# Kernel optimization log

Hardware: AMD Instinct MI355X
Metric: run time of the kernel (lower is better)

Reference implementation:

```python
import math
import jax, jax.numpy as jnp
from jax import lax

D_MODEL = 2048
BATCH = 32
SEQ = 256
DEPTH = 4
DEC_BATCH = 4
DEC_SEQ = 2048
PAST_LEN = 512

GRID_W = 64
N_BRANCH = 4
BRANCH_W = D_MODEL // 2
GQA_HEAD_DIM = 128
GQA_Q_HEADS = BRANCH_W // GQA_HEAD_DIM
GQA_KV_HEADS = 2
GQA_GROUP = GQA_Q_HEADS // GQA_KV_HEADS
SSD_INNER = BRANCH_W
SSD_HEAD_DIM = 64
SSD_HEADS = SSD_INNER // SSD_HEAD_DIM
SSD_GROUPS = 2
SSD_STATE = 128
SSD_CONV = 5
SSD_CHUNK = 128
SSD_CONV_CH = SSD_INNER + 2 * SSD_GROUPS * SSD_STATE
MLA_HEADS = 8
MLA_NOPE = 128
MLA_ROPE = 64
MLA_V = BRANCH_W // MLA_HEADS
MLA_Q_LORA = 512
MLA_KV_LORA = 256
S5_WIDTH = BRANCH_W
S5_GROUP_CH = 16
S5_GROUPS = S5_WIDTH // S5_GROUP_CH
S5_STATE = 64
FFN_HIDDEN = -(-8 * D_MODEL // (3 * 256)) * 256
Q_BLOCK = 128
ROPE_THETA = 10000.0
NORM_EPS = 1e-6
IN_SPLITS = (N_BRANCH * D_MODEL, GQA_Q_HEADS * GQA_HEAD_DIM, GQA_KV_HEADS * GQA_HEAD_DIM,
             GQA_KV_HEADS * GQA_HEAD_DIM, SSD_INNER, SSD_CONV_CH, 2 * SSD_HEADS,
             MLA_Q_LORA, MLA_KV_LORA + MLA_ROPE, S5_WIDTH)
IN_COLS = sum(IN_SPLITS)


def rms_norm(x, g):
    xf = x.astype(jnp.float32)
    y = xf * lax.rsqrt(jnp.mean(xf * xf, axis=-1, keepdims=True) + NORM_EPS)
    return (y * g.astype(jnp.float32)).astype(x.dtype)


def axial_rope_tables(seq_len, dim):
    rows = seq_len // GRID_W
    t = jnp.arange(rows * GRID_W)
    row = (t // GRID_W).astype(jnp.float32)
    col = (t % GRID_W).astype(jnp.float32)
    nf = dim // 4
    inv = ROPE_THETA ** (-jnp.arange(nf, dtype=jnp.float32) / nf)
    ang = jnp.stack([row[:, None] * inv, col[:, None] * inv], axis=1)
    return jnp.cos(ang), jnp.sin(ang)


def apply_axial_rope(x, cos, sin):
    shp = x.shape
    xr = x.astype(jnp.float32).reshape(shp[:-1] + (2, 2, shp[-1] // 4))
    x0, x1 = xr[..., 0, :], xr[..., 1, :]
    cs, sn = cos[:, None], sin[:, None]
    out = jnp.stack([x0 * cs - x1 * sn, x0 * sn + x1 * cs], axis=-2)
    return out.reshape(shp).astype(x.dtype)


def block_attention(q, k, v, scale):
    bsz, lq, g, r, dk = q.shape
    dv = v.shape[-1]
    nb = lq // Q_BLOCK
    qb = jnp.moveaxis(q.reshape(bsz, nb, Q_BLOCK, g, r, dk), 1, 0)

    def one_block(qblk):
        s = jnp.einsum('bqgrd,bkgd->bgrqk', qblk, k).astype(jnp.float32) * scale
        p = jax.nn.softmax(s, axis=-1).astype(v.dtype)
        return jnp.einsum('bgrqk,bkge->bqgre', p, v)

    o = lax.map(one_block, qb)
    return jnp.moveaxis(o, 0, 1).reshape(bsz, lq, g, r, dv)


def dwconv_centred(x, w, bias):
    ch = x.shape[-1]
    pad = w.shape[0] // 2
    out = lax.conv_general_dilated(x, w[:, None, :], window_strides=(1,), padding=((pad, pad),),
                                   dimension_numbers=('NWC', 'WIO', 'NWC'), feature_group_count=ch)
    return out + bias


def segsum(x):
    t = x.shape[-1]
    xr = jnp.broadcast_to(x[..., :, None], x.shape + (t,))
    low = jnp.tril(jnp.ones((t, t), dtype=bool), -1)
    cs = jnp.cumsum(jnp.where(low, xr, 0.0), axis=-2)
    return jnp.where(jnp.tril(jnp.ones((t, t), dtype=bool)), cs, -jnp.inf)


def ssd_scan(x, dt, a_head, bm, cm, h0):
    bsz, l, nh, hp = x.shape
    ng, ns = bm.shape[-2:]
    r = nh // ng
    nc = l // SSD_CHUNK
    xs = (x * dt[..., None]).reshape(bsz, nc, SSD_CHUNK, ng, r, hp)
    da = jnp.moveaxis((dt * a_head).reshape(bsz, nc, SSD_CHUNK, ng, r), 2, -1)
    bc = bm.reshape(bsz, nc, SSD_CHUNK, ng, ns)
    cc = cm.reshape(bsz, nc, SSD_CHUNK, ng, ns)
    a_cum = jnp.cumsum(da, axis=-1)
    cb = jnp.einsum('bclgn,bcsgn->bcgls', cc, bc)
    att = cb[:, :, :, None] * jnp.exp(segsum(da))
    y_diag = jnp.einsum('bcgrls,bcsgrp->bclgrp', att, xs)
    decay_states = jnp.exp(a_cum[..., -1:] - a_cum)
    states = jnp.einsum('bcsgn,bcgrs,bcsgrp->bcgrpn', bc, decay_states, xs)
    states = jnp.concatenate([h0.astype(jnp.float32).reshape(bsz, 1, ng, r, hp, ns), states], axis=1)
    chunk_a = jnp.pad(jnp.moveaxis(a_cum[..., -1], 1, -1), ((0, 0), (0, 0), (0, 0), (1, 0)))
    new_states = jnp.einsum('bgrzc,bcgrpn->bzgrpn', jnp.exp(segsum(chunk_a)), states)
    y_off = jnp.einsum('bclgn,bcgrpn,bcgrl->bclgrp', cc, new_states[:, :-1], jnp.exp(a_cum))
    y = (y_diag + y_off).reshape(bsz, l, nh, hp)
    return y, new_states[:, -1].reshape(bsz, nh, hp, ns)


def complex_linear_combine(e1, e2):
    a1r, a1i, b1r, b1i = e1
    a2r, a2i, b2r, b2i = e2
    return (a2r * a1r - a2i * a1i, a2r * a1i + a2i * a1r,
            a2r * b1r - a2i * b1i + b2r, a2r * b1i + a2i * b1r + b2i)


def gqa_mixer(q, k, v, lp, rope, ctx_kv):
    bsz, l, _ = q.shape
    q = rms_norm(q.reshape(bsz, l, GQA_Q_HEADS, GQA_HEAD_DIM), lp['gqa_qn_g'])
    k = rms_norm(k.reshape(bsz, l, GQA_KV_HEADS, GQA_HEAD_DIM), lp['gqa_kn_g'])
    v = v.reshape(bsz, l, GQA_KV_HEADS, GQA_HEAD_DIM)
    own = (k, v)
    if ctx_kv is not None:
        cos, sin = rope
        q = apply_axial_rope(q, cos, sin)
        k = jnp.concatenate([apply_axial_rope(k, cos, sin), ctx_kv[0]], axis=1)
        v = jnp.concatenate([v, ctx_kv[1]], axis=1)
    o = block_attention(q.reshape(bsz, l, GQA_KV_HEADS, GQA_GROUP, GQA_HEAD_DIM), k, v, GQA_HEAD_DIM ** -0.5)
    return o.reshape(bsz, l, GQA_Q_HEADS * GQA_HEAD_DIM), own


def ssd_mixer(z, xbc, dt_raw, lp, h0):
    bsz, l, _ = z.shape
    xbc = jax.nn.silu(dwconv_centred(xbc, lp['ssd_conv_w'], lp['ssd_conv_b']))
    xs, bm, cm = jnp.split(xbc, [SSD_INNER, SSD_INNER + SSD_GROUPS * SSD_STATE], axis=-1)
    xs = xs.reshape(bsz, l, SSD_HEADS, SSD_HEAD_DIM).astype(jnp.float32)
    bm = bm.reshape(bsz, l, SSD_GROUPS, SSD_STATE).astype(jnp.float32)
    cm = cm.reshape(bsz, l, SSD_GROUPS, SSD_STATE).astype(jnp.float32)
    dt = jax.nn.softplus(dt_raw.astype(jnp.float32).reshape(bsz, l, 2, SSD_HEADS)
                         + lp['ssd_dt_bias'].astype(jnp.float32))
    a = -jnp.exp(lp['ssd_a_log'].astype(jnp.float32))
    rev = lambda t: jnp.flip(t, axis=1)
    y_f, h_f = ssd_scan(xs, dt[:, :, 0], a[0], bm, cm, h0[:, 0])
    y_b, h_b = ssd_scan(rev(xs), rev(dt[:, :, 1]), a[1], rev(bm), rev(cm), h0[:, 1])
    y = y_f + rev(y_b) + lp['ssd_d'].astype(jnp.float32)[:, None] * xs
    y = y.reshape(bsz, l, SSD_INNER) * jax.nn.silu(z.astype(jnp.float32))
    return rms_norm(y, lp['ssd_norm_g']).astype(z.dtype), jnp.stack([h_f, h_b], axis=1)


def mla_mixer(qd, kvd, lp, rope, ctx):
    bsz, l, _ = qd.shape
    q = (rms_norm(qd, lp['mla_qn_g']) @ lp['mla_w_uq']).reshape(bsz, l, MLA_HEADS, MLA_NOPE + MLA_ROPE)
    q_nope, q_pe = jnp.split(q, [MLA_NOPE], axis=-1)
    ckv, kpe = jnp.split(kvd, [MLA_KV_LORA], axis=-1)
    ckv = rms_norm(ckv, lp['mla_kvn_g'])
    own = (ckv, kpe)
    if ctx is not None:
        cos, sin = rope
        q_pe = apply_axial_rope(q_pe, cos, sin)
        kpe = apply_axial_rope(kpe[:, :, None, :], cos, sin)[:, :, 0]
        ckv = jnp.concatenate([ckv, ctx[0]], axis=1)
        kpe = jnp.concatenate([kpe, ctx[1]], axis=1)
    lk = ckv.shape[1]
    kv = (ckv @ lp['mla_w_ukv']).reshape(bsz, lk, MLA_HEADS, MLA_NOPE + MLA_V)
    k_nope, v = jnp.split(kv, [MLA_NOPE], axis=-1)
    k = jnp.concatenate([k_nope, jnp.broadcast_to(kpe[:, :, None, :], (bsz, lk, MLA_HEADS, MLA_ROPE))], axis=-1)
    q = jnp.concatenate([q_nope, q_pe], axis=-1)[:, :, :, None, :]
    o = block_attention(q, k, v, (MLA_NOPE + MLA_ROPE) ** -0.5)
    return o.reshape(bsz, l, MLA_HEADS * MLA_V), own


def s5_mixer(u, lp, h0):
    bsz, l, _ = u.shape
    f32 = jnp.float32
    uf = u.astype(f32)
    ug = uf.reshape(bsz, l, S5_GROUPS, S5_GROUP_CH)
    bu_re = jnp.einsum('blgh,gph->lbgp', ug, lp['s5_b_re'].astype(f32))
    bu_im = jnp.einsum('blgh,gph->lbgp', ug, lp['s5_b_im'].astype(f32))
    lam_re = lp['s5_lam_re'].astype(f32)
    lam_im = lp['s5_lam_im'].astype(f32)
    step = jnp.exp(lp['s5_log_step'].astype(f32))[..., None]
    mag = jnp.exp(lam_re * step)
    ab_re = mag * jnp.cos(lam_im * step)
    ab_im = mag * jnp.sin(lam_im * step)
    den = lam_re * lam_re + lam_im * lam_im
    k_re = ((ab_re - 1.0) * lam_re + ab_im * lam_im) / den
    k_im = (ab_im * lam_re - (ab_re - 1.0) * lam_im) / den
    h0 = h0.astype(f32)
    sums_re, sums_im, finals = [], [], []
    for d in range(2):
        b_re = k_re[d] * bu_re - k_im[d] * bu_im
        b_im = k_re[d] * bu_im + k_im[d] * bu_re
        first = 0 if d == 0 else l - 1
        last = l - 1 if d == 0 else 0
        h0_re, h0_im = h0[:, d, 0], h0[:, d, 1]
        b_re = b_re.at[first].add(ab_re[d] * h0_re - ab_im[d] * h0_im)
        b_im = b_im.at[first].add(ab_re[d] * h0_im + ab_im[d] * h0_re)
        a_re = jnp.broadcast_to(ab_re[d], (l, 1, S5_GROUPS, S5_STATE))
        a_im = jnp.broadcast_to(ab_im[d], (l, 1, S5_GROUPS, S5_STATE))
# ... rest of the reference not shown
```

## Files before the change

kernel.hip:

```cpp
#include <hip/hip_runtime.h>
#include <cstdio>
#include <cstdint>
#include <cmath>
#define MK_N_LAUNCHES 1
#define REP_MASK 0u
namespace pg8 {
#define PG8_LAS __attribute__((address_space(3)))
typedef unsigned short bf16_t;
typedef short bf16x8 __attribute__((ext_vector_type(8)));
typedef float f32x4 __attribute__((ext_vector_type(4)));
typedef unsigned u32x4 __attribute__((ext_vector_type(4)));
constexpr int BM = 256, BK = 64, HALF = 128, HTB = HALF * BK * 2  , STAGE_BYTES = 8 * HTB, NXCD = 8, WGM = 8;

__host__ __device__ __forceinline__ int lds_byte(int r, int c) { const int st = (r >> 4) * 2 + (c >> 5), rr = r & 15, cc = c & 31, ob = rr * 64 + cc * 2; return st * 1024 + (ob ^ (((ob >> 9) & 1) << 5)); }
__host__ __device__ __forceinline__ void stage_rc(int b, int& R, int& C) { const int st = b / 1024, sb = b % 1024, swz = sb ^ (((sb >> 9) & 1) << 5); R = (st >> 1) * 16 + swz / 64; C = (st & 1) * 32 + (swz % 64) / 2; }
__host__ __device__ __forceinline__ int perm32(int rho) { const int n = rho >> 4, i = rho & 15; return 8 * (i >> 2) + 4 * n + (i & 3); }

struct Unit { int pm, pn; };
struct Gemm { const bf16_t* A; const bf16_t* Bt; int M, N, K; };

struct StaticOrder {
    int nM, nN, nwg, G, c;
    __host__ __device__ void init(int M, int N, int G_, int c_) { nM = M / BM; nN = N / BM; nwg = nM * nN; G = G_; c = c_; }
    __host__ __device__ bool next(int i, Unit& u) const {
// ... 273 lines not shown
using u32x4  = __attribute__((ext_vector_type(4))) unsigned;
constexpr int NW = 8, QBLK = 32, KVBLK = 64, DV = 128;
constexpr float THR = 8.f;
#ifndef QKT_GRP
#define QKT_GRP 4
#endif
#define ATT_SBAR() __builtin_amdgcn_sched_barrier(0)
template <int DK> struct Cfg {
  static constexpr float SCALE = DK == 128 ? 0.088388347648318440f : 0.072168783648703220f;
  static constexpr int KROW = DK * 2;
  static constexpr int SHM_V = KVBLK * DV * 2, SHM_K = KVBLK * DK * 2;
  static constexpr int SHM = 2 * SHM_V + 2 * SHM_K + NW * 64 * 4;
  static constexpr int NKC = DK / 64;
};
__device__ __forceinline__ int crow(int r, int hi) { return (r & 3) + 8 * (r >> 2) + 4 * hi; }
__device__ __forceinline__ unsigned cvtpk(float lo, float hi) { typedef float f32x2_t_ __attribute__((ext_vector_type(2))); typedef __bf16 bf16x2_t_ __attribute__((ext_vector_type(2))); const f32x2_t_ v_ = {lo, hi}; const bf16x2_t_ b_ = __builtin_convertvector(v_, bf16x2_t_); return __builtin_bit_cast(unsigned, b_); }
template <int DK> __device__ __forceinline__ int kswz(int row, int colB) { return row * (DK * 2) + (colB ^ ((row & 7) << 4)); }

template <int DK> __device__ __forceinline__ void partialSM(f32x16& p0, f32x16& p1, float& m_reg, float& mn, float& alpha) {
  constexpr float SCALE = Cfg<DK>::SCALE; constexpr float C = SCALE * 1.4426950408889634f;
  float pmax = p0[0]; for (int r = 1; r < 16; ++r) pmax = fmaxf(pmax, p0[r]); for (int r = 0; r < 16; ++r) pmax = fmaxf(pmax, p1[r]);
  { auto rr = __builtin_amdgcn_permlane32_swap(__float_as_uint(pmax), __float_as_uint(pmax), false, false);
    pmax = fmaxf(__uint_as_float(rr[0]), __uint_as_float(rr[1])); }
  if (__builtin_expect(__all(pmax - m_reg <= THR / SCALE), 1)) { mn = m_reg; alpha = 1.f; }
  else { mn = fmaxf(m_reg, pmax); alpha = __builtin_amdgcn_exp2f((m_reg - mn) * C); m_reg = mn; }
  float mnC = -mn * C;
  for (int r = 0; r < 16; ++r) p0[r] = fmaf(p0[r], C, mnC); for (int r = 0; r < 16; ++r) p1[r] = fmaf(p1[r], C, mnC);
  for (int r = 0; r < 16; ++r) p0[r] = __builtin_amdgcn_exp2f(p0[r]);
}
__device__ __forceinline__ void finishSM(f32x16& p0, f32x16& p1, float alpha, float& l_reg, bf16x8& pa0, bf16x8& pa1, bf16x8& pa2, bf16x8& pa3) {
  for (int r = 0; r < 16; ++r) p1[r] = __builtin_amdgcn_exp2f(p1[r]);
  float ps = 0; for (int r = 0; r < 16; ++r) ps += p0[r]; for (int r = 0; r < 16; ++r) ps += p1[r];
  { auto rr = __builtin_amdgcn_permlane32_swap(__float_as_uint(ps), __float_as_uint(ps), false, false);
    ps = __uint_as_float(rr[0]) + __uint_as_float(rr[1]); }
  l_reg = l_reg * alpha + ps;
#define ATT_PK4(P, BASE, OUT) do { unsigned a0 = cvtpk(P[BASE + 0], P[BASE + 1]), a1 = cvtpk(P[BASE + 2], P[BASE + 3]);   \
    unsigned b0 = cvtpk(P[BASE + 4], P[BASE + 5]), b1 = cvtpk(P[BASE + 6], P[BASE + 7]);                              \
    auto r0 = __builtin_amdgcn_permlane32_swap(a0, b0, false, false); auto r1 = __builtin_amdgcn_permlane32_swap(a1, b1, false, false); \
    u32x4 w = {r0[0], r1[0], r0[1], r1[1]}; OUT = *reinterpret_cast<bf16x8*>(&w); } while (0)
  ATT_PK4(p0, 0, pa0); ATT_PK4(p0, 8, pa1); ATT_PK4(p1, 0, pa2); ATT_PK4(p1, 8, pa3);
#undef ATT_PK4
}
template <int DK> __device__ __forceinline__ void qkt(f32x16& p0, f32x16& p1, const char* Ks, const bf16x8* qr, int r32, int hi) {
  p0 = f32x16{}; p1 = f32x16{};
#pragma unroll
  for (int d0 = 0; d0 < DK / 16; ++d0) { int cb = (d0 * 16 + hi * 8) * 2;
    bf16x8 b0 = *reinterpret_cast<const bf16x8*>(Ks + kswz<DK>(r32, cb));
    bf16x8 b1 = *reinterpret_cast<const bf16x8*>(Ks + kswz<DK>(32 + r32, cb));
    const bf16x8 q = qr[d0];
    p0 = __builtin_amdgcn_mfma_f32_32x32x16_bf16(b0, q, p0, 0, 0, 0);
    p1 = __builtin_amdgcn_mfma_f32_32x32x16_bf16(b1, q, p1, 0, 0, 0);
  }
}
__device__ __forceinline__ int v_st(int k, int c) { const int kk = (k & ~0xC) | ((k & 4) << 1) | ((k & 8) >> 1); return ((kk >> 3) * 4 + (c >> 5)) * 512 + ((kk & 7) * 32 + (c & 31)) * 2; }
__device__ __forceinline__ int v_rd_base(int lane) { return ((lane & 3) << 3) | (((lane >> 2) & 3) << 6) | (((lane >> 4) & 1) << 5) | (((lane >> 5) & 1) << 8); }
constexpr int v_rd_off(int d0, int ks, int half) { return d0 * 512 + ks * 4096 + half * 2048; }
template <int OFF> __device__ __forceinline__ s16x4 tr_read(int vb) {
  s16x4 r; asm volatile("ds_read_b64_tr_b16 %0, %1 offset:%2" : "=&v"(r) : "v"(vb), "i"(OFF) : "memory"); return r;
}
template <int D0> __device__ __forceinline__ void pv_one(f32x16& od, int vb, bf16x8 pa0, bf16x8 pa1, bf16x8 pa2, bf16x8 pa3) {
  const s16x4 l0 = tr_read<v_rd_off(D0, 0, 0)>(vb), h0 = tr_read<v_rd_off(D0, 0, 1)>(vb), l1 = tr_read<v_rd_off(D0, 1, 0)>(vb), h1 = tr_read<v_rd_off(D0, 1, 1)>(vb);
  const s16x4 l2 = tr_read<v_rd_off(D0, 2, 0)>(vb), h2 = tr_read<v_rd_off(D0, 2, 1)>(vb), l3 = tr_read<v_rd_off(D0, 3, 0)>(vb), h3 = tr_read<v_rd_off(D0, 3, 1)>(vb);
  asm volatile("s_waitcnt lgkmcnt(0)" ::: "memory"); ATT_SBAR();
#define ATT_PK(L, H) (bf16x8){L[0], L[1], L[2], L[3], H[0], H[1], H[2], H[3]}
  od = __builtin_amdgcn_mfma_f32_32x32x16_bf16(pa0, ATT_PK(l0, h0), od, 0, 0, 0);
  od = __builtin_amdgcn_mfma_f32_32x32x16_bf16(pa1, ATT_PK(l1, h1), od, 0, 0, 0);
  od = __builtin_amdgcn_mfma_f32_32x32x16_bf16(pa2, ATT_PK(l2, h2), od, 0, 0, 0);
  od = __builtin_amdgcn_mfma_f32_32x32x16_bf16(pa3, ATT_PK(l3, h3), od, 0, 0, 0);
#undef ATT_PK
}
__device__ __forceinline__ void pv_d0(f32x16* o, int vb, bf16x8 pa0, bf16x8 pa1, bf16x8 pa2, bf16x8 pa3) {
  pv_one<0>(o[0], vb, pa0, pa1, pa2, pa3); pv_one<1>(o[1], vb, pa0, pa1, pa2, pa3); pv_one<2>(o[2], vb, pa0, pa1, pa2, pa3); pv_one<3>(o[3], vb, pa0, pa1, pa2, pa3);
}
template <int DK, int SDEPTH, int ldq, int ldk, int ldv, int ldo>
__device__ __forceinline__ void attn_body(const unsigned short* __restrict__ Qb, const unsigned short* __restrict__ Kh, const unsigned short* __restrict__ Vh,
                                          unsigned short* __restrict__ Ob, int seq, char* lds) {
  using C_ = Cfg<DK>; constexpr int SHM_V = C_::SHM_V, SHM_K = C_::SHM_K, NKC = C_::NKC, CPR = DK / 8;
  int tid_ = threadIdx.x; asm volatile("" : "+v"(tid_));
  const int tid = tid_, wid = tid >> 6, lane = tid & 63, r32 = lane & 31, hi = lane >> 5;
  char* V_lds = lds; char* K_lds = lds + 2 * SHM_V;
  float* ws = (float*)(lds + 2 * SHM_V + 2 * SHM_K) + wid * 64; float* li_l = ws; float* al_l = ws + 32;
  float m_reg = -1e30f, l_reg = 0; f32x16 o[4] = {}; bf16x8 qr[DK / 16];
  const unsigned short* Qw = Qb + (long)(wid * QBLK + r32) * ldq + hi * 8;
#pragma unroll
  for (int d0 = 0; d0 < DK / 16; ++d0) qr[d0] = *reinterpret_cast<const bf16x8*>(Qw + d0 * 16);
  const int sr = tid >> 4, sc = (tid & 15) * 8, vst0 = v_st(sr, sc), vst1 = v_st(32 + sr, sc);
  unsigned kgo[NKC], klo[NKC];
#pragma unroll
  for (int i = 0; i < NKC; ++i) { const int c = tid + 512 * i, kr_ = c / CPR, kc_ = (c % CPR) * 8; kgo[i] = (unsigned)(kr_ * ldk + kc_) * 2u; klo[i] = (unsigned)kswz<DK>(kr_, kc_ * 2); }
  const unsigned vgo0 = (unsigned)(sr * ldv + sc) * 2u, vgo1 = (unsigned)((32 + sr) * ldv + sc) * 2u;
  const int vb0 = (int)(uintptr_t)V_lds + v_rd_base(lane);
  struct { bf16x8 vs0, vs1; bf16x8 ks[NKC]; } sr_[SDEPTH];
#define ATT_SLOAD(i, k0) do { const char* _vt = (const char*)Vh + (size_t)(k0) * (ldv * 2); const char* _kt = (const char*)Kh + (size_t)(k0) * (ldk * 2); \
    sr_[i].vs0 = *reinterpret_cast<const bf16x8*>(_vt + vgo0); sr_[i].vs1 = *reinterpret_cast<const bf16x8*>(_vt + vgo1); \
    _Pragma("unroll") for (int _c = 0; _c < NKC; ++_c) sr_[i].ks[_c] = *reinterpret_cast<const bf16x8*>(_kt + kgo[_c]); } while (0)
#define ATT_SWRITE(b, i) do { *(bf16x8*)(V_lds + (b) * SHM_V + vst0) = sr_[i].vs0; *(bf16x8*)(V_lds + (b) * SHM_V + vst1) = sr_[i].vs1; \
    _Pragma("unroll") for (int _c = 0; _c < NKC; ++_c) *(bf16x8*)(K_lds + (b) * SHM_K + klo[_c]) = sr_[i].ks[_c]; } while (0)
#define ATT_SWAIT() do { if constexpr (SDEPTH == 2) asm volatile("s_waitcnt vmcnt(%0)" :: "n"(2 + NKC) : "memory"); else asm volatile("s_waitcnt vmcnt(0)" ::: "memory"); } while (0)
#define ATT_RESC(a) do { if (__any((a) < 1.f)) { if (hi == 0) al_l[r32] = (a); asm volatile("s_waitcnt lgkmcnt(0)" ::: "memory"); \
    for (int d = 0; d < 4; ++d) for (int r = 0; r < 16; ++r) o[d][r] *= al_l[crow(r, hi)]; } } while (0)
  f32x16 pA0, pA1, pB0, pB1; float mnA, mnB, alA, alB; bf16x8 pa0, pa1, pa2, pa3; const int NT = seq / KVBLK;
  constexpr int SE = 0, SO = SDEPTH - 1;
  ATT_SLOAD(SE, 0); asm volatile("s_waitcnt vmcnt(0)" ::: "memory"); ATT_SWRITE(0, SE); __syncthreads();
  qkt<DK>(pA0, pA1, K_lds, qr, r32, hi); partialSM<DK>(pA0, pA1, m_reg, mnA, alA);
  ATT_SLOAD(SO, KVBLK); if constexpr (SDEPTH == 2) { if (2 < NT) ATT_SLOAD(SE, 2 * KVBLK); }
  ATT_SWAIT(); ATT_SWRITE(1, SO); __syncthreads();
// ... 7 lines not shown
    ATT_SBAR(); qkt<DK>(pA0, pA1, K_lds, qr, r32, hi);
    finishSM(pB0, pB1, alB, l_reg, pa0, pa1, pa2, pa3); ATT_SBAR();
    if (SDEPTH == 1 || j + 3 < NT) ATT_SLOAD(SE, (j + 1 + SDEPTH) * KVBLK); ATT_SBAR();
    pv_d0(o, vb0 + SHM_V, pa0, pa1, pa2, pa3); partialSM<DK>(pA0, pA1, m_reg, mnA, alA);
    __syncthreads(); if (SDEPTH == 1 || j + 3 < NT) ATT_SWAIT(); else asm volatile("s_waitcnt vmcnt(0)" ::: "memory"); ATT_SWRITE(1, SO);
    ATT_RESC(alA); __syncthreads();
  }
  ATT_SBAR(); qkt<DK>(pB0, pB1, K_lds + SHM_K, qr, r32, hi);
  finishSM(pA0, pA1, alA, l_reg, pa0, pa1, pa2, pa3); ATT_SBAR();
  pv_d0(o, vb0, pa0, pa1, pa2, pa3); partialSM<DK>(pB0, pB1, m_reg, mnB, alB);
  __syncthreads(); ATT_RESC(alB);
  finishSM(pB0, pB1, alB, l_reg, pa0, pa1, pa2, pa3); ATT_SBAR();
  pv_d0(o, vb0 + SHM_V, pa0, pa1, pa2, pa3);
  if (hi == 0) li_l[r32] = l_reg; asm volatile("s_waitcnt lgkmcnt(0)" ::: "memory");
  float rli[16];
#pragma unroll
  for (int r = 0; r < 16; ++r) rli[r] = __builtin_amdgcn_rcpf(li_l[crow(r, hi)]);
  unsigned short* Ow = Ob + (long)(wid * QBLK) * ldo;
#pragma unroll
  for (int r = 0; r < 16; ++r) { int orow = crow(r, hi);
#pragma unroll
    for (int d0 = 0; d0 < 4; ++d0) { const float v = o[d0][r] * rli[r]; unsigned u = __float_as_uint(v); u += 0x7fffu + ((u >> 16) & 1u); Ow[(long)orow * ldo + d0 * 32 + r32] = (unsigned short)(u >> 16); } }
  __syncthreads();
#undef ATT_SLOAD
#undef ATT_SWRITE
#undef ATT_SWAIT
#undef ATT_RESC
}
template <int DK, int ldq, int ldk, int ldv, int ldo, class CV>
__device__ __forceinline__ void attn_body_simple(const unsigned short* __restrict__ Qb, const unsigned short* __restrict__ Kh, const unsigned short* __restrict__ Vh,
                                                 unsigned short* __restrict__ Ob, int seq, char* lds, CV& cv) {
  using C_ = Cfg<DK>; constexpr int SHM_V = C_::SHM_V, SHM_K = C_::SHM_K, NKC = C_::NKC, CPR = DK / 8;
  int tid_ = threadIdx.x; asm volatile("" : "+v"(tid_));
  const int tid = tid_, wid = tid >> 6, lane = tid & 63, r32 = lane & 31, hi = lane >> 5;
  char* V_lds = lds; char* K_lds = lds + 2 * SHM_V;
  float* ws = (float*)(lds + 2 * SHM_V + 2 * SHM_K) + wid * 64; float* li_l = ws; float* al_l = ws + 32;
  float m_reg = -1e30f, l_reg = 0; f32x16 o[4] = {}; bf16x8 qr[DK / 16];
  const unsigned short* Qw = Qb + (long)(wid * QBLK + r32) * ldq + hi * 8;
#pragma unroll
  for (int d0 = 0; d0 < DK / 16; ++d0) qr[d0] = *reinterpret_cast<const bf16x8*>(Qw + d0 * 16);
  const int sr = tid >> 4, sc = (tid & 15) * 8, vst0 = v_st(sr, sc), vst1 = v_st(32 + sr, sc);
  unsigned kgo[NKC], klo[NKC];
#pragma unroll
  for (int i = 0; i < NKC; ++i) { const int c = tid + 512 * i, kr_ = c / CPR, kc_ = (c % CPR) * 8; kgo[i] = (unsigned)(kr_ * ldk + kc_) * 2u; klo[i] = (unsigned)kswz<DK>(kr_, kc_ * 2); }
  const unsigned vgo0 = (unsigned)(sr * ldv + sc) * 2u, vgo1 = (unsigned)((32 + sr) * ldv + sc) * 2u;
  const int vb0 = (int)(uintptr_t)V_lds + v_rd_base(lane);
  bf16x8 vs0, vs1, ks[NKC];
#define ATS_LOAD(k0) do { const char* _vt = (const char*)Vh + (size_t)(k0) * (ldv * 2); const char* _kt = (const char*)Kh + (size_t)(k0) * (ldk * 2); \
    vs0 = *reinterpret_cast<const bf16x8*>(_vt + vgo0); vs1 = *reinterpret_cast<const bf16x8*>(_vt + vgo1); \
    _Pragma("unroll") for (int _c = 0; _c < NKC; ++_c) ks[_c] = *reinterpret_cast<const bf16x8*>(_kt + kgo[_c]); } while (0)
#define ATS_WRITE(b) do { *(bf16x8*)(V_lds + (b) * SHM_V + vst0) = vs0; *(bf16x8*)(V_lds + (b) * SHM_V + vst1) = vs1; \
    _Pragma("unroll") for (int _c = 0; _c < NKC; ++_c) *(bf16x8*)(K_lds + (b) * SHM_K + klo[_c]) = ks[_c]; } while (0)
  const int NT = seq / KVBLK; float cw[32];
#define ATT_STAGE_BAR() do { asm volatile("s_waitcnt lgkmcnt(0)" ::: "memory"); __builtin_amdgcn_s_barrier(); ATT_SBAR(); } while (0)
  const bool lead = wid < 4;
  ATS_LOAD(0); asm volatile("s_waitcnt vmcnt(0)" ::: "memory"); ATS_WRITE(0); __syncthreads();
  if (!lead) ATT_STAGE_BAR();
  for (int j = 0; j < NT; ++j) {
    const int b = j & 1;
    cv.end(cw);
    if (j + 1 < NT) ATS_LOAD((j + 1) * KVBLK);
    if ((j & 1) == 0) cv.begin(cw);
    ATT_STAGE_BAR();
    f32x16 p0, p1; float mn, al; bf16x8 pa0, pa1, pa2, pa3;
    qkt<DK>(p0, p1, K_lds + b * SHM_K, qr, r32, hi);
    ATT_STAGE_BAR();
    partialSM<DK>(p0, p1, m_reg, mn, al);
    if (__any(al < 1.f)) { if (hi == 0) al_l[r32] = al; asm volatile("s_waitcnt lgkmcnt(0)" ::: "memory");
      for (int d = 0; d < 4; ++d) for (int r = 0; r < 16; ++r) o[d][r] *= al_l[crow(r, hi)]; }
    finishSM(p0, p1, al, l_reg, pa0, pa1, pa2, pa3);
    ATT_STAGE_BAR();
    pv_d0(o, vb0 + b * SHM_V, pa0, pa1, pa2, pa3);
    if (j + 1 < NT) { if (cv.pending()) asm volatile("s_waitcnt vmcnt(32)" ::: "memory"); else asm volatile("s_waitcnt vmcnt(0)" ::: "memory"); ATS_WRITE(b ^ 1); }
    ATT_STAGE_BAR();
  }
  if (lead) ATT_STAGE_BAR();
  cv.end(cw);
  if (hi == 0) li_l[r32] = l_reg; asm volatile("s_waitcnt lgkmcnt(0)" ::: "memory");
  float rli[16];
#pragma unroll
  for (int r = 0; r < 16; ++r) rli[r] = __builtin_amdgcn_rcpf(li_l[crow(r, hi)]);
  unsigned short* Ow = Ob + (long)(wid * QBLK) * ldo;
#pragma unroll
  for (int r = 0; r < 16; ++r) { int orow = crow(r, hi);
#pragma unroll
    for (int d0 = 0; d0 < 4; ++d0) { const float v = o[d0][r] * rli[r]; unsigned u = __float_as_uint(v); u += 0x7fffu + ((u >> 16) & 1u); Ow[(long)orow * ldo + d0 * 32 + r32] = (unsigned short)(u >> 16); } }
  __syncthreads();
#undef ATS_LOAD
#undef ATS_WRITE
}
}
namespace ssd {
typedef short bf16x8 __attribute__((ext_vector_type(8)));
typedef short v4i16_t __attribute__((ext_vector_type(4)));
typedef float f32x4 __attribute__((ext_vector_type(4)));
typedef unsigned u32x2v __attribute__((ext_vector_type(2)));
typedef unsigned u32x4v __attribute__((ext_vector_type(4)));
#define SSD_LAS __attribute__((address_space(3)))
constexpr int T = 128, LD_B = 136, LD_X = 72, LD_A = 136, LD_S = 136;
constexpr int OFF_B = 0, OFF_X = OFF_B + T * LD_B * 2, OFF_XW = OFF_X + T * LD_X * 2, OFF_A = OFF_XW + T * LD_X * 2, OFF_S = OFF_A + T * LD_A * 2, OFF_E = OFF_S + 64 * LD_S * 2, OFF_W = OFF_E + 512, OFF_DT = OFF_W + 512, OFF_MISC = OFF_DT + 512, LDS_BYTES = OFF_MISC + 64;
static_assert(LDS_BYTES <= 131072, "ssd LDS");
__device__ __forceinline__ unsigned cvt_pk(float lo, float hi) { typedef float f32x2_t_ __attribute__((ext_vector_type(2))); typedef __bf16 bf16x2_t_ __attribute__((ext_vector_type(2))); const f32x2_t_ v_ = {lo, hi}; const bf16x2_t_ b_ = __builtin_convertvector(v_, bf16x2_t_); return __builtin_bit_cast(unsigned, b_); }
__device__ __forceinline__ bf16x8 tr8(const SSD_LAS unsigned char* p, int rowstride_bytes) {
    const v4i16_t a = __builtin_amdgcn_ds_read_tr16_b64_v4i16((SSD_LAS v4i16_t*)p);
    const v4i16_t b = __builtin_amdgcn_ds_read_tr16_b64_v4i16((SSD_LAS v4i16_t*)(p + 4 * rowstride_bytes));
    return (bf16x8){a[0], a[1], a[2], a[3], b[0], b[1], b[2], b[3]};
}
__device__ __forceinline__ void ssd_unit(SSD_LAS unsigned char* lds, const unsigned short* __restrict__ XBC, const float* __restrict__ DT, unsigned short* __restrict__ Y,
                                         int row0, int nc, int h, int dir, float a_h, const float* __restrict__ h0, float* __restrict__ hout) {
    int tid_ = threadIdx.x; asm volatile("" : "+v"(tid_));
    const int tid = tid_, w = tid >> 6, lane = tid & 63, li = lane & 15, g = lane >> 4, grp = h >> 3;
    SSD_LAS float* Es = (SSD_LAS float*)(lds + OFF_E); SSD_LAS float* Ws = (SSD_LAS float*)(lds + OFF_W); SSD_LAS float* Dts = (SSD_LAS float*)(lds + OFF_DT); SSD_LAS float* Misc = (SSD_LAS float*)(lds + OFF_MISC);
    f32x4 st[4];
#pragma unroll
    for (int pt = 0; pt < 4; ++pt) st[pt] = h0 ? *(const f32x4*)(h0 + (size_t)(16 * pt + li) * 128 + 16 * w + 4 * g) : (f32x4){0.f, 0.f, 0.f, 0.f};
#pragma unroll
    for (int pt = 0; pt < 4; ++pt) { u32x2v pk; pk.x = cvt_pk(st[pt][0], st[pt][1]); pk.y = cvt_pk(st[pt][2], st[pt][3]); *(SSD_LAS u32x2v*)(lds + OFF_S + ((16 * pt + li) * LD_S + 16 * w + 4 * g) * 2) = pk; }
    u32x4v bv[4]; u32x4v xv[2]; float dtv = 0.f;
#define SSD_PREFETCH(tq) do { _Pragma("unroll") for (int i = 0; i < 4; ++i) { const int ch = tid + 512 * i, r = ch >> 4, cc = (ch & 15) * 8; bv[i] = *(const u32x4v*)(XBC + (size_t)((tq) + r) * 1536 + 1024 + grp * 128 + cc); } \
        _Pragma("unroll") for (int i = 0; i < 2; ++i) { const int ch = tid + 512 * i, r = ch >> 3, cc = (ch & 7) * 8; xv[i] = *(const u32x4v*)(XBC + (size_t)((tq) + r) * 1536 + h * 64 + cc); } \
        dtv = DT[(size_t)((tq) + (tid & 127)) * 32 + dir * 16 + h]; } while (0)
    SSD_PREFETCH(row0 + (dir ? nc - 1 : 0) * T);
    for (int ci = 0; ci < nc; ++ci) {
        const int c = dir ? nc - 1 - ci : ci; const int t0 = row0 + c * T;
        bf16x8 cf[4];
#pragma unroll
        for (int k = 0; k < 4; ++k) cf[k] = *(const bf16x8*)(XBC + (size_t)(t0 + 16 * w + li) * 1536 + 1280 + grp * 128 + 32 * k + 8 * g);
        if (tid < 128) {
            const float da = dtv * a_h; float p = da;
// ... 433 lines not shown
            for (int e = 0; e < 8; ++e) x[e] *= rstd * g[e];
            *(u32x4*)(ACKV + kr * 256 + 8 * lane) = pack8f(x);
            if (!lat) { float* o = F.out + O_CKV + orow * 256 + 8 * lane; *(f32x4*)o = (f32x4){x[0], x[1], x[2], x[3]}; *(f32x4*)(o + 4) = (f32x4){x[4], x[5], x[6], x[7]}; } }
          if (lane < 4) { float x0[8], x1[8]; unpack8(ldp0, x0); unpack8(ldp1, x1);
            if (!lat) { float* o = F.out + O_KPE + orow * 64 + axp * 32 + fop; *(f32x4*)o = (f32x4){x0[0], x0[1], x0[2], x0[3]}; *(f32x4*)(o + 4) = (f32x4){x0[4], x0[5], x0[6], x0[7]};
                        *(f32x4*)(o + 16) = (f32x4){x1[0], x1[1], x1[2], x1[3]}; *(f32x4*)(o + 20) = (f32x4){x1[4], x1[5], x1[6], x1[7]}; }
            else { const float2* tp = tC + (axp ? colpos : rowpos) * 16 + fop;
#pragma unroll
                for (int e = 0; e < 8; ++e) { const float2 cs = tp[e]; const float a = x0[e], b = x1[e]; x0[e] = a * cs.x - b * cs.y; x1[e] = a * cs.y + b * cs.x; } }
            const u32x4 w0 = pack8f(x0), w1 = pack8f(x1);
#pragma unroll
            for (int hh = 0; hh < 8; ++hh) { bf16* k = KM + kr * 1536 + hh * 192 + 128 + axp * 32 + fop; *(u32x4*)k = w0; *(u32x4*)(k + 16) = w1; } }
        }
        { const float* cw = F.in[I_CONVW] + (size_t)layer * 5 * 1536; const float* cb = F.in[I_CONVB] + layer * 1536;
#pragma unroll
          for (int i = 0; i < 3; ++i) { const int ch = 8 * lane + 512 * i; float acc[8];
            { const f32x4 b0 = *(const f32x4*)(cb + ch), b1 = *(const f32x4*)(cb + ch + 4); acc[0] = b0[0]; acc[1] = b0[1]; acc[2] = b0[2]; acc[3] = b0[3]; acc[4] = b1[0]; acc[5] = b1[1]; acc[6] = b1[2]; acc[7] = b1[3]; }
#pragma unroll
            for (int k = 0; k < 5; ++k) { float x[8]; unpack8(ldc[i][k], x);
                const f32x4 w0 = *(const f32x4*)(cw + k * 1536 + ch), w1 = *(const f32x4*)(cw + k * 1536 + ch + 4);
                acc[0] += w0[0] * x[0]; acc[1] += w0[1] * x[1]; acc[2] += w0[2] * x[2]; acc[3] += w0[3] * x[3]; acc[4] += w1[0] * x[4]; acc[5] += w1[1] * x[5]; acc[6] += w1[2] * x[6]; acc[7] += w1[3] * x[7]; }
#pragma unroll
            for (int e = 0; e < 8; ++e) acc[e] = acc[e] * sigm(acc[e]);
            *(u32x4*)(XBC + (size_t)m * 1536 + ch) = pack8f(acc); }
          if (lane < 32) { const float raw = __uint_as_float((unsigned)lddt << 16) + F.in[I_DTB][layer * 32 + lane]; const float ey = __expf(raw); DT[(size_t)m * 32 + lane] = raw > 20.f ? raw : (ey < 1e-3f ? ey * (1.0f - 0.5f * ey) : __logf(1.0f + ey)); }
        }
    }
    { LAS unsigned char* wl = F.lds + F.wave * s5::WAVE_LDS; float* S5E = (float*)(F.ws + WS_S5E);
      for (int e = F.gw; e < 4096; e += F.NGW) { const int b = e >> 10, seg = (e >> 7) & 7, g = (e >> 1) & 63, dir = e & 1;
        s5::Ctx c; s5::load_ctx(c, F.ws + WS_S5C + (size_t)((layer * 2 + dir) * 64 + g) * s5::CD_BYTES, nullptr, lane, false);
        float hr = 0.f, hi = 0.f;
        s5::s5_epass(c, wl, lane, dir, PROJ + (size_t)(MCTX + b * 2048 + seg * 256) * NIN + C_S5U + g * 16, NIN, hr, hi);
        float* eo = S5E + ((((size_t)b * 8 + seg) * 64 + g) * 2 + dir) * 128; eo[lane] = hr; eo[64 + lane] = hi; } }
}
__device__ __forceinline__ void phase_ssd_finish(Frame& F, int layer) {
    const bf16* PROJ = (const bf16*)(F.ws + WS_PROJ); const bf16* XBC = (const bf16*)(F.ws + WS_XBC); const bf16* YF = (const bf16*)(F.ws + WS_YF); const bf16* YB = (const bf16*)(F.ws + WS_YB);
    bf16* OB = (bf16*)(F.ws + WS_O) + (size_t)1 * MROWS * 1024; const int lane = F.lane;
    const float dh = F.in[I_SSDD][layer * 16 + (lane >> 2)]; const float* g = F.in[I_SSDNG] + layer * 1024 + 16 * lane;
    for (int m = F.gw; m < MROWS; m += F.NGW) {
        float x[16], z[16], y[16]; unpack8(*(const u32x4*)(XBC + (size_t)m * 1536 + 16 * lane), x); unpack8(*(const u32x4*)(XBC + (size_t)m * 1536 + 16 * lane + 8), x + 8);
        unpack8(*(const u32x4*)(PROJ + (size_t)m * NIN + C_SZ + 16 * lane), z); unpack8(*(const u32x4*)(PROJ + (size_t)m * NIN + C_SZ + 16 * lane + 8), z + 8);
        float ss = 0.f; float yf[16], yb[16];
        unpack8(*(const u32x4*)(YF + (size_t)m * 1024 + 16 * lane), yf); unpack8(*(const u32x4*)(YF + (size_t)m * 1024 + 16 * lane + 8), yf + 8);
        unpack8(*(const u32x4*)(YB + (size_t)m * 1024 + 16 * lane), yb); unpack8(*(const u32x4*)(YB + (size_t)m * 1024 + 16 * lane + 8), yb + 8);
#pragma unroll
        for (int i = 0; i < 16; ++i) { const float v = (yf[i] + yb[i] + dh * x[i]) * (z[i] * sigm(z[i])); y[i] = v; ss += v * v; }
        const float rstd = rsqrtf(wave_sum(ss) * (1.0f / 1024.0f) + EPS);
#pragma unroll
        for (int i = 0; i < 16; ++i) y[i] *= rstd * g[i];
        *(u32x4*)(OB + (size_t)m * 1024 + 16 * lane) = pack8f(y); *(u32x4*)(OB + (size_t)m * 1024 + 16 * lane + 8) = pack8f(y + 8);
    }
}
struct ConvItem { const float* src; bf16* dst; int K, N, mode, half, k0, n0; };
__device__ __forceinline__ void conv_load(const ConvItem& c, int lane, float (&w)[32]) {
    const int n = c.n0 + lane; const float* p = c.src + (size_t)c.k0 * c.N + (n < c.N ? n : c.N - 1);
#pragma unroll
    for (int i = 0; i < 32; ++i) w[i] = p[(size_t)i * c.N];
}
__device__ __forceinline__ void conv_store(const ConvItem& c, int lane, const float (&w)[32]) {
    const int n = c.n0 + lane;
    if (n < c.N) { const int row = c.mode == 0 ? n : (c.mode == 1 ? map_in(n) : map_pair(n, c.half)); bf16* d = c.dst + (size_t)row * c.K + c.k0;
#pragma unroll
        for (int j = 0; j < 4; ++j) { u32x4 o; o.x = pk2(w[8 * j], w[8 * j + 1]); o.y = pk2(w[8 * j + 2], w[8 * j + 3]); o.z = pk2(w[8 * j + 4], w[8 * j + 5]); o.w = pk2(w[8 * j + 6], w[8 * j + 7]); *(u32x4*)(d + 8 * j) = o; } }
}
constexpr int CV_A0 = 64 * 176, CV_A1 = CV_A0 + 176 * 32, CV_A2 = CV_A1 + 64 * 32, CV_A3 = CV_A2 + 4 * 32 * 32, CV_A4 = CV_A3 + 32 * 32;
constexpr int CV_B0 = 64 * 222, CV_B1 = CV_B0 + 16 * 24, CV_B2 = CV_B1 + 8 * 32;
__device__ __forceinline__ ConvItem conv_decode(int set, int it, int layer, const float* const* in, unsigned char* ws) {
    ConvItem c; char* WB = (char*)(ws + WS_W);
    if (set == 0) {
        if (it < CV_A0) { c.src = in[I_WFI] + (size_t)layer * 2048 * 11264; c.dst = (bf16*)(WB + W_FI); c.K = 2048; c.N = 11264; c.mode = 2; c.half = 5632; c.k0 = 32 * (it / 176); c.n0 = 64 * (it % 176); }
        else if (it < CV_A1) { const int r = it - CV_A0; c.src = in[I_WFO] + (size_t)layer * 5632 * 2048; c.dst = (bf16*)(WB + W_FO); c.K = 5632; c.N = 2048; c.mode = 0; c.half = 0; c.k0 = 32 * (r / 32); c.n0 = 64 * (r % 32); }
        else if (it < CV_A2) { const int r = it - CV_A1; c.src = in[I_WOUT] + (size_t)layer * 2048 * 2048; c.dst = (bf16*)(WB + W_OUT); c.K = 2048; c.N = 2048; c.mode = 0; c.half = 0; c.k0 = 32 * (r / 32); c.n0 = 64 * (r % 32); }
        else if (it < CV_A3) { const int r = it - CV_A2, br = r >> 10, q = r & 1023; c.src = in[I_WBR] + ((size_t)layer * 4 + br) * 1024 * 2048; c.dst = (bf16*)(WB + W_BR) + (size_t)br * 2048 * 1024; c.K = 1024; c.N = 2048; c.mode = 0; c.half = 0; c.k0 = 32 * (q / 32); c.n0 = 64 * (q % 32); }
        else { const int r = it - CV_A3; c.src = in[I_WGLU] + (size_t)layer * 1024 * 2048; c.dst = (bf16*)(WB + W_GLU); c.K = 1024; c.N = 2048; c.mode = 2; c.half = 1024; c.k0 = 32 * (r / 32); c.n0 = 64 * (r % 32); }
    } else {
        if (it < CV_B0) { c.src = in[I_WIN] + (size_t)layer * 2048 * 14176; c.dst = (bf16*)(WB + W_IN); c.K = 2048; c.N = 14176; c.mode = 1; c.half = 0; c.k0 = 32 * (it / 222); c.n0 = 64 * (it % 222); }
        else if (it < CV_B1) { const int r = it - CV_B0; c.src = in[I_WUQ] + (size_t)layer * 512 * 1536; c.dst = (bf16*)(WB + W_UQ); c.K = 512; c.N = 1536; c.mode = 0; c.half = 0; c.k0 = 32 * (r / 24); c.n0 = 64 * (r % 24); }
        else { const int r = it - CV_B1; c.src = in[I_WUKV] + (size_t)layer * 256 * 2048; c.dst = (bf16*)(WB + W_UKV); c.K = 256; c.N = 2048; c.mode = 0; c.half = 0; c.k0 = 32 * (r / 32); c.n0 = 64 * (r % 32); }
    }
    return c;
}
__device__ __forceinline__ void conv_run(int set, int layer, int first, int stride, const float* const* in, unsigned char* ws, int lane) {
    const int total = set == 0 ? CV_A4 : CV_B2;
    for (int it = first; it < total; it += stride) { const ConvItem c = conv_decode(set, it, layer, in, ws); float w[32]; conv_load(c, lane, w); conv_store(c, lane, w); }
}
struct AttnConv {
    const float* const* in; unsigned char* ws; int layer, gw, NGW, total, cnt, lane;
    ConvItem c; bool on;
    __device__ __forceinline__ void begin(float (&w)[32]) {
        const int it = cnt * NGW + gw; on = it < total;
        if (on) { ++cnt; c = it < CV_A4 ? conv_decode(0, it, layer, in, ws) : conv_decode(1, it - CV_A4, layer + 1, in, ws); conv_load(c, lane, w); }
    }
    __device__ __forceinline__ void end(const float (&w)[32]) { if (on) { conv_store(c, lane, w); on = false; } }
    __device__ __forceinline__ bool pending() const { return on; }
    __device__ __forceinline__ void finish() { for (int it = cnt * NGW + gw; it < total; it += NGW) { const ConvItem ci = it < CV_A4 ? conv_decode(0, it, layer, in, ws) : conv_decode(1, it - CV_A4, layer + 1, in, ws); float w[32]; conv_load(ci, lane, w); conv_store(ci, lane, w); } }
};
struct NoConv { __device__ __forceinline__ void begin(float (&)[32]) {} __device__ __forceinline__ void end(const float (&)[32]) {} __device__ __forceinline__ bool pending() const { return false; } };
template <class Epi> struct EpiConv {
    static constexpr bool PERM = Epi::PERM, AFTER_DRAIN = false;
    Epi e; const float* const* in; unsigned char* ws; int layer, set, gw, NGW, total, first; mutable int cnt;
    __device__ __forceinline__ bool keep(const pg8::Unit& u) const { return e.keep(u); }
    template <class ACC> __device__ __forceinline__ void operator()(ACC& acc, const pg8::Unit& u, int wr, int wc, int fr, int fq) const {
        const int it = first + cnt * NGW + gw; ++cnt; const bool on = it < total; const int lane = threadIdx.x & 63;
        ConvItem c; float w[32];
        if (on) { c = conv_decode(set, it, layer, in, ws); conv_load(c, lane, w); }
        e(acc, u, wr, wc, fr, fq);
        if (on) conv_store(c, lane, w);
    }
};
#define XB_TMO      128
#define XB_XCNT(j)  (256  + 64 * (j))
#define XB_XSUB(j)  (1280 + 64 * (j))
#define XB_XGEN(j)  (2304 + 64 * (j))
#define XB_TOP      3328
#define XB_TOPGEN   3392
#define XCD_BAR_WORDS 3456
#define XB_SPIN_CAP (1u << 18)

__device__ __forceinline__ unsigned xb_ld(unsigned* p)              { return __hip_atomic_load(p, __ATOMIC_RELAXED, __HIP_MEMORY_SCOPE_AGENT); }
__device__ __forceinline__ unsigned xb_add(unsigned* p, unsigned v) { return __hip_atomic_fetch_add(p, v, __ATOMIC_RELAXED, __HIP_MEMORY_SCOPE_AGENT); }
__device__ __forceinline__ unsigned xb_xcc_id() { return (unsigned)__builtin_amdgcn_s_getreg((3 << 11) | 20) & 0xFu; }
#define XB_SPIN(cond, bar) do { unsigned _sp = 0; while (cond) { __builtin_amdgcn_s_sleep(1); \
    if ((++_sp & 255u) == 0u) { if (xb_ld(&(bar)[XB_TMO])) break; if (_sp > XB_SPIN_CAP) { atomicAdd(&(bar)[XB_TMO], 1u); break; } } } } while (0)

struct XcdBarrier {
    unsigned* bar; unsigned x;
    volatile LAS unsigned* st;
};

__device__ __forceinline__ XcdBarrier xcd_barrier_post(unsigned* bar, volatile LAS unsigned* st) {
    XcdBarrier b; b.bar = bar; b.x = xb_xcc_id(); b.st = st;
    if (threadIdx.x == 0) (void)xb_add(&bar[XB_XCNT(b.x)], 1u);
    return b;
}
__device__ __forceinline__ void xcd_barrier_complete(unsigned* bar, unsigned x, unsigned& nloc, unsigned& nx) {
    const unsigned G = gridDim.x * gridDim.y * gridDim.z;
    unsigned sum, cnt, mine, sp = 0u;
    for (;;) {
        sum = 0u; cnt = 0u; mine = 0u;
#pragma unroll
        for (unsigned j = 0; j < 16; ++j) { const unsigned c = xb_ld(&bar[XB_XCNT(j)]); sum += c; cnt += (c > 0u) ? 1u : 0u; mine = (j == x) ? c : mine; }
        if (sum == G) break;
        __builtin_amdgcn_s_sleep(1);
        if ((++sp & 255u) == 0u) { if (xb_ld(&bar[XB_TMO])) break; if (sp > XB_SPIN_CAP) { atomicAdd(&bar[XB_TMO], 1u); break; } }
    }
    nloc = mine > 0u ? mine : 1u; nx = cnt > 0u ? cnt : 1u;
}

__device__ __forceinline__ void xcd_barrier(const XcdBarrier& b) {
    asm volatile("s_waitcnt vmcnt(0)" ::: "memory");
// ... 193 lines not shown
```

Measured before the change: 12.93 ms.

## Interleave weight-conversion loads into attention QK^T MFMAs and simplify tile barriers

After: 12.82 ms. Within noise of the previous version (-0.8%).

```diff
diff --git a/kernel.hip b/kernel.hip
--- a/kernel.hip
+++ b/kernel.hip
@@ -349,6 +349,18 @@
     p1 = __builtin_amdgcn_mfma_f32_32x32x16_bf16(b1, q, p1, 0, 0, 0);
   }
 }
+template <int DK, class HOOK> __device__ __forceinline__ void qkt_hook(f32x16& p0, f32x16& p1, const char* Ks, const bf16x8* qr, int r32, int hi, HOOK&& hook) {
+  p0 = f32x16{}; p1 = f32x16{};
+#pragma unroll
+  for (int d0 = 0; d0 < DK / 16; ++d0) { int cb = (d0 * 16 + hi * 8) * 2;
+    bf16x8 b0 = *reinterpret_cast<const bf16x8*>(Ks + kswz<DK>(r32, cb));
+    bf16x8 b1 = *reinterpret_cast<const bf16x8*>(Ks + kswz<DK>(32 + r32, cb));
+    const bf16x8 q = qr[d0];
+    p0 = __builtin_amdgcn_mfma_f32_32x32x16_bf16(b0, q, p0, 0, 0, 0);
+    p1 = __builtin_amdgcn_mfma_f32_32x32x16_bf16(b1, q, p1, 0, 0, 0);
+    __builtin_amdgcn_sched_barrier(0); hook(d0); __builtin_amdgcn_sched_barrier(0);
+  }
+}
 __device__ __forceinline__ int v_st(int k, int c) { const int kk = (k & ~0xC) | ((k & 4) << 1) | ((k & 8) >> 1); return ((kk >> 3) * 4 + (c >> 5)) * 512 + ((kk & 7) * 32 + (c & 31)) * 2; }
 __device__ __forceinline__ int v_rd_base(int lane) { return ((lane & 3) << 3) | (((lane >> 2) & 3) << 6) | (((lane >> 4) & 1) << 5) | (((lane >> 5) & 1) << 8); }
 constexpr int v_rd_off(int d0, int ks, int half) { return d0 * 512 + ks * 4096 + half * 2048; }
@@ -462,29 +474,27 @@
 #define ATS_WRITE(b) do { *(bf16x8*)(V_lds + (b) * SHM_V + vst0) = vs0; *(bf16x8*)(V_lds + (b) * SHM_V + vst1) = vs1; \
     _Pragma("unroll") for (int _c = 0; _c < NKC; ++_c) *(bf16x8*)(K_lds + (b) * SHM_K + klo[_c]) = ks[_c]; } while (0)
   const int NT = seq / KVBLK; float cw[32];
-#define ATT_STAGE_BAR() do { asm volatile("s_waitcnt lgkmcnt(0)" ::: "memory"); __builtin_amdgcn_s_barrier(); ATT_SBAR(); } while (0)
-  const bool lead = wid < 4;
-  ATS_LOAD(0); asm volatile("s_waitcnt vmcnt(0)" ::: "memory"); ATS_WRITE(0); __syncthreads();
-  if (!lead) ATT_STAGE_BAR();
-  for (int j = 0; j < NT; ++j) {
-    const int b = j & 1;
-    cv.end(cw);
-    if (j + 1 < NT) ATS_LOAD((j + 1) * KVBLK);
-    if ((j & 1) == 0) cv.begin(cw);
-    ATT_STAGE_BAR();
-    f32x16 p0, p1; float mn, al; bf16x8 pa0, pa1, pa2, pa3;
-    qkt<DK>(p0, p1, K_lds + b * SHM_K, qr, r32, hi);
-    ATT_STAGE_BAR();
-    partialSM<DK>(p0, p1, m_reg, mn, al);
-    if (__any(al < 1.f)) { if (hi == 0) al_l[r32] = al; asm volatile("s_waitcnt lgkmcnt(0)" ::: "memory");
-      for (int d = 0; d < 4; ++d) for (int r = 0; r < 16; ++r) o[d][r] *= al_l[crow(r, hi)]; }
-    finishSM(p0, p1, al, l_reg, pa0, pa1, pa2, pa3);
-    ATT_STAGE_BAR();
-    pv_d0(o, vb0 + b * SHM_V, pa0, pa1, pa2, pa3);
-    if (j + 1 < NT) { if (cv.pending()) asm volatile("s_waitcnt vmcnt(32)" ::: "memory"); else asm volatile("s_waitcnt vmcnt(0)" ::: "memory"); ATS_WRITE(b ^ 1); }
-    ATT_STAGE_BAR();
+  ATS_LOAD(0); __builtin_amdgcn_s_waitcnt(0x0F70)  ; ATS_WRITE(0); __syncthreads();
+#define ATT_TILE(J, B) do { const int j = (J); constexpr int b = (B); \
+    if (b == 0) { cv.end(cw); cv.decode(); }                       \
+    if (j + 1 < NT) ATS_LOAD((j + 1) * KVBLK); \
+    ATT_SBAR(); \
+    f32x16 p0, p1; float mn, al; bf16x8 pa0, pa1, pa2, pa3; \
+    if constexpr (CV::RIDES && DK == 128) qkt_hook<DK>(p0, p1, K_lds + b * SHM_K, qr, r32, hi, [&](int d0) { if ((d0 & 1) == 0) cv.part(cw, b * 4 + (d0 >> 1)); });     \
+    else qkt<DK>(p0, p1, K_lds + b * SHM_K, qr, r32, hi); \
+    partialSM<DK>(p0, p1, m_reg, mn, al); \
+    if (__any(al < 1.f)) { if (hi == 0) al_l[r32] = al; asm volatile("s_waitcnt lgkmcnt(0)" ::: "memory"); \
+      for (int d = 0; d < 4; ++d) for (int r = 0; r < 16; ++r) o[d][r] *= al_l[crow(r, hi)]; } \
+    finishSM(p0, p1, al, l_reg, pa0, pa1, pa2, pa3); ATT_SBAR(); \
+    pv_d0(o, vb0 + b * SHM_V, pa0, pa1, pa2, pa3); \
+    if (j + 1 < NT) { if constexpr (CV::RIDES && DK == 128) asm volatile("s_waitcnt vmcnt(4)" ::: "memory"); else asm volatile("s_waitcnt vmcnt(0)" ::: "memory"); ATS_WRITE(b ^ 1); } \
+    __syncthreads(); } while (0)
+  for (int jj = 0; jj < NT; jj += 2) {
+    ATT_TILE(jj, 0);
+    if (jj + 1 < NT) ATT_TILE(jj + 1, 1);
   }
-  if (lead) ATT_STAGE_BAR();
+#undef ATT_TILE
+  if (NT & 1) cv.rest(cw);
   cv.end(cw);
   if (hi == 0) li_l[r32] = l_reg; asm volatile("s_waitcnt lgkmcnt(0)" ::: "memory");
   float rli[16];
@@ -1024,16 +1034,20 @@
     }
 }
 struct ConvItem { const float* src; bf16* dst; int K, N, mode, half, k0, n0; };
+typedef float cvf4 __attribute__((ext_vector_type(4)));
+__device__ __forceinline__ const float* conv_ptr(const ConvItem& c, int lane) { const int n4 = c.n0 + 4 * (lane & 15); return c.src + (size_t)(c.k0 + 8 * (lane >> 4)) * c.N + (n4 < c.N ? n4 : c.N - 4); }
+__device__ __forceinline__ void conv_load1(const float* p, size_t N, int i, float (&w)[32]) { const cvf4 v = *(const cvf4*)(p + (size_t)i * N); w[4 * i] = v[0]; w[4 * i + 1] = v[1]; w[4 * i + 2] = v[2]; w[4 * i + 3] = v[3]; }
 __device__ __forceinline__ void conv_load(const ConvItem& c, int lane, float (&w)[32]) {
-    const int n = c.n0 + lane; const float* p = c.src + (size_t)c.k0 * c.N + (n < c.N ? n : c.N - 1);
-#pragma unroll
-    for (int i = 0; i < 32; ++i) w[i] = p[(size_t)i * c.N];
+    const float* p = conv_ptr(c, lane);
+#pragma unroll
+    for (int i = 0; i < 8; ++i) conv_load1(p, (size_t)c.N, i, w);
 }
 __device__ __forceinline__ void conv_store(const ConvItem& c, int lane, const float (&w)[32]) {
-    const int n = c.n0 + lane;
-    if (n < c.N) { const int row = c.mode == 0 ? n : (c.mode == 1 ? map_in(n) : map_pair(n, c.half)); bf16* d = c.dst + (size_t)row * c.K + c.k0;
-#pragma unroll
-        for (int j = 0; j < 4; ++j) { u32x4 o; o.x = pk2(w[8 * j], w[8 * j + 1]); o.y = pk2(w[8 * j + 2], w[8 * j + 3]); o.z = pk2(w[8 * j + 4], w[8 * j + 5]); o.w = pk2(w[8 * j + 6], w[8 * j + 7]); *(u32x4*)(d + 8 * j) = o; } }
+    const int n4 = c.n0 + 4 * (lane & 15);
+    if (n4 < c.N) {
+#pragma unroll
+        for (int j = 0; j < 4; ++j) { const int n = n4 + j; const int row = c.mode == 0 ? n : (c.mode == 1 ? map_in(n) : map_pair(n, c.half)); bf16* d = c.dst + (size_t)row * c.K + c.k0 + 8 * (lane >> 4);
+            u32x4 o; o.x = pk2(w[j], w[4 + j]); o.y = pk2(w[8 + j], w[12 + j]); o.z = pk2(w[16 + j], w[20 + j]); o.w = pk2(w[24 + j], w[28 + j]); *(u32x4*)d = o; } }
 }
 constexpr int CV_A0 = 64 * 176, CV_A1 = CV_A0 + 176 * 32, CV_A2 = CV_A1 + 64 * 32, CV_A3 = CV_A2 + 4 * 32 * 32, CV_A4 = CV_A3 + 32 * 32;
 constexpr int CV_B0 = 64 * 222, CV_B1 = CV_B0 + 16 * 24, CV_B2 = CV_B1 + 8 * 32;
@@ -1065,9 +1079,16 @@
     }
     __device__ __forceinline__ void end(const float (&w)[32]) { if (on) { conv_store(c, lane, w); on = false; } }
     __device__ __forceinline__ bool pending() const { return on; }
+    static constexpr bool RIDES = true;
+    __device__ __forceinline__ void decode() { const int it = cnt * NGW + gw; on = it < total; const int ic = on ? it : total - 1; cnt += on ? 1 : 0; c = ic < CV_A4 ? conv_decode(0, ic, layer, in, ws) : conv_decode(1, ic - CV_A4, layer + 1, in, ws); }
+    __device__ __forceinline__ void part(float (&w)[32], int i) { conv_load1(conv_ptr(c, lane), (size_t)c.N, i, w); }
+    __device__ __forceinline__ void rest(float (&w)[32]) { const float* p = conv_ptr(c, lane);
+#pragma unroll
+        for (int i = 4; i < 8; ++i) conv_load1(p, (size_t)c.N, i, w); }
     __device__ __forceinline__ void finish() { for (int it = cnt * NGW + gw; it < total; it += NGW) { const ConvItem ci = it < CV_A4 ? conv_decode(0, it, layer, in, ws) : conv_decode(1, it - CV_A4, layer + 1, in, ws); float w[32]; conv_load(ci, lane, w); conv_store(ci, lane, w); } }
 };
-struct NoConv { __device__ __forceinline__ void begin(float (&)[32]) {} __device__ __forceinline__ void end(const float (&)[32]) {} __device__ __forceinline__ bool pending() const { return false; } };
+struct NoConv { static constexpr bool RIDES = false; __device__ __forceinline__ void begin(float (&)[32]) {} __device__ __forceinline__ void end(const float (&)[32]) {} __device__ __forceinline__ bool pending() const { return false; }
+    __device__ __forceinline__ void decode() {} __device__ __forceinline__ void part(float (&)[32], int) {} __device__ __forceinline__ void rest(float (&)[32]) {} };
 template <class Epi> struct EpiConv {
     static constexpr bool PERM = Epi::PERM, AFTER_DRAIN = false;
     Epi e; const float* const* in; unsigned char* ws; int layer, set, gw, NGW, total, first; mutable int cnt;
```
